# Kernel optimization log

Measured on AMD Instinct MI355X. Metric: run time of the kernel, lower is better.

## Reference

```python
import math
import jax, jax.numpy as jnp
from jax import lax

D_MODEL = 1024
BATCH = 16
SEQ = 2048
DEPTH = 4

GRID_W = 64
CTX_LEN = 256
HEAD_DIM = 64
ROPE_BASE = 10000.0
EPS = 1e-6
Q_BLOCK = 128
N_MOD = 6
D_FF = 4 * D_MODEL
N_EVEN = (DEPTH + 1) // 2
N_ODD = DEPTH // 2

GQA_Q_HEADS = 12
GQA_KV_HEADS = 4
GQA_GROUP = GQA_Q_HEADS // GQA_KV_HEADS
GQA_Q_W = GQA_Q_HEADS * HEAD_DIM
GQA_KV_W = GQA_KV_HEADS * HEAD_DIM
SSM_WIDTH = 256
SSM_GROUP = 16
SSM_GROUPS = SSM_WIDTH // SSM_GROUP
SSM_STATE = 64
SSM_DT_MIN = 0.001
SSM_DT_MAX = 0.1
EVEN_IN_W = GQA_Q_W + 2 * GQA_KV_W + SSM_WIDTH
EVEN_MIX_W = GQA_Q_W + SSM_WIDTH

MLA_HEADS = 8
MLA_Q_RANK = 512
MLA_KV_RANK = 256
MLA_NOPE = 64
MLA_ROPE = 32
MLA_QK = MLA_NOPE + MLA_ROPE
MLA_V = 64
NA_HEADS = 8
NA_W = NA_HEADS * HEAD_DIM
NA_WIN_R = 8
NA_WIN_C = 16
ODD_IN_W = MLA_Q_RANK + MLA_KV_RANK + MLA_ROPE + 3 * NA_W
ODD_MIX_W = MLA_HEADS * MLA_V + NA_W


def rms_norm(x, g):
    xf = x.astype(jnp.float32)
    y = xf * lax.rsqrt(jnp.mean(jnp.square(xf), axis=-1, keepdims=True) + EPS)
    return (y * g.astype(jnp.float32)).astype(x.dtype)


def modulate(x, g, shift, scale):
    return rms_norm(x, g) * (1 + scale) + shift


def axial_rope_tables(n_tokens, rot_dim):
    t = jnp.arange(n_tokens)
    rows = (t // GRID_W).astype(jnp.float32)
    cols = (t % GRID_W).astype(jnp.float32)
    axis_dim = rot_dim // 2
    freqs = ROPE_BASE ** (-jnp.arange(0, axis_dim, 2, dtype=jnp.float32) / axis_dim)
    ang_r = rows[:, None] * freqs
    ang_c = cols[:, None] * freqs
    ang = jnp.concatenate([ang_r, ang_r, ang_c, ang_c], axis=-1)
    return jnp.cos(ang), jnp.sin(ang)


def apply_axial_rope(x, cos, sin):
    xf = x.astype(jnp.float32)
    x1, x2, x3, x4 = jnp.split(xf, 4, axis=-1)
    rot = jnp.concatenate([-x2, x1, -x4, x3], axis=-1)
    return (xf * cos[:, None, :] + rot * sin[:, None, :]).astype(x.dtype)


def blocked_attention(q, k, v, scale):
    b, n = q.shape[:2]
    nb = n // Q_BLOCK
    qb = jnp.swapaxes(q.reshape((b, nb, Q_BLOCK) + q.shape[2:]), 0, 1)

    def one_block(qblk):
        s = jnp.einsum('bqkgd,bskd->bkgqs', qblk, k, preferred_element_type=jnp.float32) * scale
        p = jax.nn.softmax(s, axis=-1).astype(v.dtype)
        return jnp.einsum('bkgqs,bskd->bqkgd', p, v)

    out = lax.map(one_block, qb)
    return jnp.swapaxes(out, 0, 1).reshape((b, n) + out.shape[3:])


def s5_discretize(lam_re, lam_im, log_dt, b_re, b_im):
    f32 = jnp.float32
    lam_re, lam_im = lam_re.astype(f32), lam_im.astype(f32)
    dt = jnp.exp(log_dt.astype(f32))[:, None]
    mag = jnp.exp(lam_re * dt)
    a_re = mag * jnp.cos(lam_im * dt)
    a_im = mag * jnp.sin(lam_im * dt)
    den = jnp.square(lam_re) + jnp.square(lam_im)
    f_re = ((a_re - 1.0) * lam_re + a_im * lam_im) / den
    f_im = (a_im * lam_re - (a_re - 1.0) * lam_im) / den
    b_re, b_im = b_re.astype(f32), b_im.astype(f32)
    bb_re = f_re[..., None] * b_re - f_im[..., None] * b_im
    bb_im = f_re[..., None] * b_im + f_im[..., None] * b_re
    return a_re, a_im, bb_re, bb_im


def _complex_affine_combine(e1, e2):
    a1r, a1i, b1r, b1i = e1
    a2r, a2i, b2r, b2i = e2
    return (a2r * a1r - a2i * a1i, a2r * a1i + a2i * a1r,
            a2r * b1r - a2i * b1i + b2r, a2r * b1i + a2i * b1r + b2i)


def s5_scan(u, a_re, a_im, bb_re, bb_im, h0=None):
    n = u.shape[1]
    bu_re = jnp.einsum('bngp,gsp->bngs', u, bb_re)
    bu_im = jnp.einsum('bngp,gsp->bngs', u, bb_im)
    shape = (1, n) + a_re.shape
    ar = jnp.broadcast_to(a_re, shape)
    ai = jnp.broadcast_to(a_im, shape)
    p_re, p_im, h_re, h_im = lax.associative_scan(_complex_affine_combine, (ar, ai, bu_re, bu_im), axis=1)
    if h0 is not None:
        h0_re, h0_im = h0[0][:, None], h0[1][:, None]
        h_re = h_re + p_re * h0_re - p_im * h0_im
        h_im = h_im + p_re * h0_im + p_im * h0_re
    return h_re, h_im


def s5_readout(h_re, h_im, c_re, c_im):
    return jnp.einsum('bngs,gps->bngp', h_re, c_re) - jnp.einsum('bngs,gps->bngp', h_im, c_im)


def maybe_flip(t, d):
    return t[:, ::-1] if d == 1 else t


def s5_mixer(u_lat, u_ctx, lam_re, lam_im, log_dt, b_re, b_im, c_re, c_im, d_skip, w_glu, b_glu, need_ctx):
    f32 = jnp.float32
    out_dtype = u_lat.dtype

    def grouped(u):
        return u.astype(f32).reshape(u.shape[:2] + (SSM_GROUPS, SSM_GROUP))

    ul, uc = grouped(u_lat), grouped(u_ctx)
    d_g = d_skip.astype(f32).reshape(SSM_GROUPS, SSM_GROUP)
    y_lat = d_g * ul
    y_ctx = d_g * uc if need_ctx else None
    for d in range(2):
        a_re, a_im, bb_re, bb_im = s5_discretize(lam_re[d], lam_im[d], log_dt[d], b_re[d], b_im[d])
        cr, ci = c_re[d].astype(f32), c_im[d].astype(f32)
        hc_re, hc_im = s5_scan(maybe_flip(uc, d), a_re, a_im, bb_re, bb_im)
        hl_re, hl_im = s5_scan(maybe_flip(ul, d), a_re, a_im, bb_re, bb_im, h0=(hc_re[:, -1], hc_im[:, -1]))
        y_lat = y_lat + maybe_flip(s5_readout(hl_re, hl_im, cr, ci), d)
        if need_ctx:
            y_ctx = y_ctx + maybe_flip(s5_readout(hc_re, hc_im, cr, ci), d)
    wg, bg = w_glu.astype(f32), b_glu.astype(f32)

    def glu(y):
        y = jax.nn.gelu(y.reshape(y.shape[:2] + (SSM_WIDTH,)))
        return (y * jax.nn.sigmoid(y @ wg + bg)).astype(out_dtype)

    return glu(y_lat), (glu(y_ctx) if need_ctx else None)


def even_mixer(h_lat, h_ctx, w_in, w_out, g_q, g_k, lam_re, lam_im, log_dt, b_re, b_im, c_re, c_im,
               d_skip, w_glu, b_glu, need_ctx):
    b, n, _ = h_lat.shape
    n_ctx = h_ctx.shape[1]
    cos, sin = axial_rope_tables(n, HEAD_DIM)
    cuts = [GQA_Q_W, GQA_Q_W + GQA_KV_W, GQA_Q_W + 2 * GQA_KV_W]

    def project(h):
        t = h.shape[:2]
        q, k, v, u = jnp.split(h @ w_in, cuts, axis=-1)
        q = rms_norm(q.reshape(t + (GQA_Q_HEADS, HEAD_DIM)), g_q)
        k = rms_norm(k.reshape(t + (GQA_KV_HEADS, HEAD_DIM)), g_k)
        v = v.reshape(t + (GQA_KV_HEADS, HEAD_DIM))
        return q, k, v, u

    def grouped_q(q):
        return q.reshape(q.shape[:2] + (GQA_KV_HEADS, GQA_GROUP, HEAD_DIM))

    q_l, k_l, v_l, u_l = project(h_lat)
    q_c, k_c, v_c, u_c = project(h_ctx)
    q_l = apply_axial_rope(q_l, cos, sin)
    k_l = apply_axial_rope(k_l, cos, sin)
    scale = HEAD_DIM ** -0.5
    att_l = blocked_attention(grouped_q(q_l), jnp.concatenate([k_c, k_l], axis=1),
                              jnp.concatenate([v_c, v_l], axis=1), scale).reshape(b, n, GQA_Q_W)
    ssm_l, ssm_c = s5_mixer(u_l, u_c, lam_re, lam_im, log_dt, b_re, b_im, c_re, c_im, d_skip, w_glu, b_glu, need_ctx)
    out_l = jnp.concatenate([att_l, ssm_l], axis=-1) @ w_out
    out_c = None
    if need_ctx:
        att_c = blocked_attention(grouped_q(q_c), k_c, v_c, scale).reshape(b, n_ctx, GQA_Q_W)
        out_c = jnp.concatenate([att_c, ssm_c], axis=-1) @ w_out
    return out_l, out_c


def neighbourhood_attention(q, k, v, k_ctx, v_ctx, rpb, rows):
    b, n, h, dh = q.shape
    wr = min(NA_WIN_R, rows)
    n_loc = wr * NA_WIN_C
    scale = dh ** -0.5
    kg = k.reshape(b, rows, GRID_W, h, dh)
    vg = v.reshape(b, rows, GRID_W, h, dh)
    qg = jnp.swapaxes(q.reshape(b, rows, GRID_W, h, dh), 0, 1)
    row_start = jnp.clip(jnp.arange(rows) - wr // 2, 0, rows - wr)
    q_col = jnp.arange(GRID_W)
    col_idx = jnp.clip(q_col - NA_WIN_C // 2, 0, GRID_W - NA_WIN_C)[:, None] + jnp.arange(NA_WIN_C)
    col_bias = rpb[:, :, col_idx - q_col[:, None] + (NA_WIN_C - 1)]

    def one_row(args):
        r, q_row = args
        rs = row_start[r]
        kw = lax.dynamic_slice_in_dim(kg, rs, wr, axis=1)[:, :, col_idx]
        vw = lax.dynamic_slice_in_dim(vg, rs, wr, axis=1)[:, :, col_idx]
        bias = jnp.transpose(col_bias[:, rs + jnp.arange(wr) - r + (NA_WIN_R - 1)], (0, 2, 1, 3))
        s_loc = jnp.einsum('bqhd,bjqchd->bhqjc', q_row, kw, preferred_element_type=jnp.float32) * scale + bias
        s_ctx = jnp.einsum('bqhd,bshd->bhqs', q_row, k_ctx, preferred_element_type=jnp.float32) * scale
        s = jnp.concatenate([s_loc.reshape(b, h, GRID_W, n_loc), s_ctx], axis=-1)
        p = jax.nn.softmax(s, axis=-1).astype(v.dtype)
        p_loc = p[..., :n_loc].reshape(b, h, GRID_W, wr, NA_WIN_C)
        return (jnp.einsum('bhqjc,bjqchd->bqhd', p_loc, vw)
                + jnp.einsum('bhqs,bshd->bqhd', p[..., n_loc:], v_ctx))

    out = lax.map(one_row, (jnp.arange(rows), qg))
    return jnp.swapaxes(out, 0, 1).reshape(b, n, h * dh)


def odd_mixer(h_lat, h_ctx, w_in, w_out, g_cq, g_ckv, w_uq, w_ukv, g_mq, g_mk, g_nq, g_nk, rpb, need_ctx):
    b, n, _ = h_lat.shape
    n_ctx = h_ctx.shape[1]
    rows = n // GRID_W
    cos, sin = axial_rope_tables(n, MLA_ROPE)
    c1 = MLA_Q_RANK
    c2 = c1 + MLA_KV_RANK
    c3 = c2 + MLA_ROPE
    cuts = [c1, c2, c3, c3 + NA_W, c3 + 2 * NA_W]

    def project(h):
        t = h.shape[:2]
        cq, ckv, kr, nq, nk, nv = jnp.split(h @ w_in, cuts, axis=-1)
        q = (rms_norm(cq, g_cq) @ w_uq).reshape(t + (MLA_HEADS, MLA_QK))
        kv = (rms_norm(ckv, g_ckv) @ w_ukv).reshape(t + (MLA_HEADS, MLA_NOPE + MLA_V))
        k = jnp.concatenate([kv[..., :MLA_NOPE],
                             jnp.broadcast_to(kr[:, :, None, :], t + (MLA_HEADS, MLA_ROPE))], axis=-1)
        mla = (rms_norm(q, g_mq), rms_norm(k, g_mk), kv[..., MLA_NOPE:])
        na = (rms_norm(nq.reshape(t + (NA_HEADS, HEAD_DIM)), g_nq),
              rms_norm(nk.reshape(t + (NA_HEADS, HEAD_DIM)), g_nk),
              nv.reshape(t + (NA_HEADS, HEAD_DIM)))
        return mla, na

    def rope_tail(t):
# ... rest of the reference not shown
```

## Files before the change

### kernel.hip

```cpp
#include <hip/hip_runtime.h>
#include <hip/hip_cooperative_groups.h>
#include <cstdio>
namespace cg = cooperative_groups;

typedef unsigned short u16;
using bf16x8 = __attribute__((ext_vector_type(8))) short;
using f32x16 = __attribute__((ext_vector_type(16))) float;
using f32x4 = __attribute__((ext_vector_type(4))) float;
typedef __attribute__((ext_vector_type(2))) __bf16 bf2_t;
using u32x4 = __attribute__((ext_vector_type(4))) unsigned;
#define DI __device__ __forceinline__
#define MFMA32(a, b, c) __builtin_amdgcn_mfma_f32_32x32x16_bf16((a), (b), (c), 0, 0, 0)
#define MFMA16(a, b, c) __builtin_amdgcn_mfma_f32_16x16x32_bf16((a), (b), (c), 0, 0, 0)

#ifndef GPROBE
#define GPROBE -1
#endif
#ifndef DUP_MASK
#define DUP_MASK 0
#endif
#define DUPN(bit) (((DUP_MASK) >> (bit)) & 1 ? 2 : 1)
constexpr int NTHR = 256;
constexpr int NLAT = 32768, NTOK = 36864, SP = 2304;
constexpr float EPSF = 1e-6f;
constexpr float LOG2E = 1.4426950408889634f;
constexpr int SMEM_BYTES = 73728;
constexpr int CP = 132;

constexpr size_t SZ_EIN = 1536ull * 1024 * 2, SZ_SQ = 1024ull * 1024 * 2, SZ_OIN = 2432ull * 1024 * 2;
constexpr size_t SZ_UQ = 1024ull * 512 * 2, SZ_UKV = 1024ull * 256 * 2, SZ_GLU = 256ull * 256 * 2;
constexpr size_t OFF_EIN = 0;
constexpr size_t OFF_EOUT = OFF_EIN + 2 * SZ_EIN;
constexpr size_t OFF_OIN = OFF_EOUT + 2 * SZ_SQ;
constexpr size_t OFF_OOUT = OFF_OIN + 2 * SZ_OIN;
constexpr size_t OFF_UQ = OFF_OOUT + 2 * SZ_SQ;
constexpr size_t OFF_UKV = OFF_UQ + 2 * SZ_UQ;
constexpr size_t OFF_GLU = OFF_UKV + 2 * SZ_UKV;
constexpr size_t OFF_FF1 = OFF_GLU + 2 * SZ_GLU;
constexpr size_t OFF_FF2 = OFF_FF1 + 4096ull * 1024 * 2;
constexpr size_t OFF_MODV = OFF_FF2 + 4096ull * 1024 * 2;
constexpr size_t OFF_ROPE = OFF_MODV + 4ull * 17 * 6144 * 4;
constexpr size_t OFF_SA = OFF_ROPE + 16384;
constexpr size_t OFF_SAL = OFF_SA + 4096 * 8;
constexpr size_t OFF_SBB = OFF_SAL + 4096 * 8;
constexpr size_t OFF_BAR = OFF_SBB + 4096ull * 32 * 4;
constexpr size_t OFF_XC = OFF_BAR + 16384;
constexpr size_t OFF_ABUF = OFF_XC + 4096ull * 1024 * 4;
constexpr size_t OFF_R1 = OFF_ABUF + (size_t)NTOK * 1024 * 2;
constexpr size_t E_Q = OFF_R1;
constexpr size_t E_K = E_Q + 16ull * 12 * SP * 64 * 2;
constexpr size_t E_VT = E_K + 16ull * 4 * SP * 64 * 2;
constexpr size_t E_U = E_VT + 16ull * 4 * SP * 64 * 2;
constexpr size_t E_E = E_U + (size_t)NTOK * 256 * 4;
constexpr size_t E_YG = E_E + 16ull * 16 * 2 * 36 * 64 * 8;
constexpr size_t O_CQ = OFF_R1;
constexpr size_t O_CKV = O_CQ + (size_t)NTOK * 512 * 2;
constexpr size_t O_KR = O_CKV + (size_t)NTOK * 256 * 2;
constexpr size_t O_PS = O_KR + (size_t)NTOK * 32 * 4;
constexpr size_t O_NQ = O_PS + (size_t)NTOK * 8 * 4;
constexpr size_t O_NK = O_NQ + 16ull * 8 * SP * 64 * 2;
constexpr size_t O_NVT = O_NK + 16ull * 8 * SP * 64 * 2;
constexpr size_t O_MQ = O_NVT + 16ull * 8 * SP * 64 * 2;
constexpr size_t O_MK = O_MQ + 16ull * 8 * SP * 96 * 2;
constexpr size_t O_MVT = O_MK + 16ull * 8 * SP * 96 * 2;
constexpr size_t O_END = O_MVT + 16ull * 8 * SP * 64 * 2;
constexpr size_t OFF_H = OFF_R1;

struct P {
  const float *x, *c, *ctx, *c_ctx, *w_mod, *b_mod, *g_norm1, *g_norm2, *w_ff1, *w_ff2;
  const float *e_w_in, *e_w_out, *e_g_q, *e_g_k, *lam_re, *lam_im, *log_dt, *b_re, *b_im, *c_re, *c_im, *ssm_d, *w_glu, *b_glu;
  const float *o_w_in, *o_w_out, *g_cq, *g_ckv, *w_uq, *w_ukv, *g_mq, *g_mk, *g_nq, *g_nk, *rpb;
  float* out;
  char* ws;
};

DI unsigned pack2(float a, float b) { bf2_t v; v[0] = (__bf16)a; v[1] = (__bf16)b; return __builtin_bit_cast(unsigned, v); }
DI u16 f2bf(float a) { __bf16 v = (__bf16)a; return __builtin_bit_cast(u16, v); }
DI float bf2f(u16 v) { return __uint_as_float(((unsigned)v) << 16); }
#define GSYNC() do { for (int dd_ = 0; dd_ < DUPN(4); ++dd_) xcd_barrier(xb); } while (0)
DI int otid() { int t = threadIdx.x; asm volatile("" : "+v"(t)); return t; }
DI int tok_row(int b, int pos) { return pos < 256 ? NLAT + b * 256 + pos : b * 2048 + pos - 256; }


#define XB_TMO      128
#define XB_XCNT(j)  (256  + 64 * (j))
#define XB_XSUB(j)  (1280 + 64 * (j))
#define XB_XGEN(j)  (2304 + 64 * (j))
#define XB_TOP      3328
#define XB_TOPGEN   3392
#define XCD_BAR_WORDS 3456
#define XB_SPIN_CAP (1u << 22)
#define LAS __attribute__((address_space(3)))
DI unsigned xb_ld(unsigned* p) { return __hip_atomic_load(p, __ATOMIC_RELAXED, __HIP_MEMORY_SCOPE_AGENT); }
DI unsigned xb_add(unsigned* p, unsigned v) { return __hip_atomic_fetch_add(p, v, __ATOMIC_RELAXED, __HIP_MEMORY_SCOPE_AGENT); }
DI unsigned xb_xcc_id() { return (unsigned)__builtin_amdgcn_s_getreg((3 << 11) | 20) & 0xFu; }
#define XB_SPIN(cond, bar) do { unsigned _sp = 0; while (cond) { __builtin_amdgcn_s_sleep(1); \
    if ((++_sp & 255u) == 0u) { if (xb_ld(&(bar)[XB_TMO])) break; if (_sp > XB_SPIN_CAP) { atomicAdd(&(bar)[XB_TMO], 1u); break; } } } } while (0)
struct XcdBarrier { unsigned* bar; unsigned x; volatile LAS unsigned* st; };
DI XcdBarrier xcd_barrier_post(unsigned* bar, volatile LAS unsigned* st) {
// ... 143 lines not shown
      float lre = p.lam_re[idx], lim = p.lam_im[idx];
      float dt = expf(p.log_dt[idx >> 6]);
      float mag = expf(lre * dt);
      float are = mag * cosf(lim * dt), aim = mag * sinf(lim * dt);
      float den = lre * lre + lim * lim;
      float fre = ((are - 1.f) * lre + aim * lim) / den;
      float fim = (aim * lre - (are - 1.f) * lim) / den;
      SA[idx] = make_float2(are, aim);
      float pr = are, pi = aim;
#pragma unroll
      for (int q = 0; q < 6; ++q) { float nr = pr * pr - pi * pi, ni = 2.f * pr * pi; pr = nr; pi = ni; }
      SAL[idx] = make_float2(pr, pi);
#pragma unroll
      for (int q = 0; q < 16; ++q) {
        float br = p.b_re[(size_t)idx * 16 + q], bi = p.b_im[(size_t)idx * 16 + q];
        SBB[(size_t)idx * 32 + q] = fre * br - fim * bi;
        SBB[(size_t)idx * 32 + 16 + q] = fre * bi + fim * br;
      }
    }
  }
  for (int t = gridDim.x - 1 - blockIdx.x; t < 3424; t += gridDim.x) {
    int j = t / 1712, r = t % 1712;
    if (r < 384) tr_tile(p.e_w_in + (size_t)j * 1024 * 1536, 1024, 1536, 1536, 0, nullptr, (u16*)(p.ws + OFF_EIN + j * SZ_EIN), r, smem);
    else if (r < 640) tr_tile(p.e_w_out + (size_t)j * 1024 * 1024, 1024, 1024, 1024, 0, nullptr, (u16*)(p.ws + OFF_EOUT + j * SZ_SQ), r - 384, smem);
    else if (r < 1248) tr_tile(p.o_w_in + (size_t)j * 1024 * 2336, 1024, 2336, 2432, 1, nullptr, (u16*)(p.ws + OFF_OIN + j * SZ_OIN), r - 640, smem);
    else if (r < 1504) tr_tile(p.o_w_out + (size_t)j * 1024 * 1024, 1024, 1024, 1024, 0, nullptr, (u16*)(p.ws + OFF_OOUT + j * SZ_SQ), r - 1248, smem);
    else if (r < 1632) tr_tile(p.w_uq + (size_t)j * 512 * 768, 512, 768, 1024, 2, p.g_cq + j * 512, (u16*)(p.ws + OFF_UQ + j * SZ_UQ), r - 1504, smem);
    else if (r < 1696) tr_tile(p.w_ukv + (size_t)j * 256 * 1024, 256, 1024, 1024, 0, p.g_ckv + j * 256, (u16*)(p.ws + OFF_UKV + j * SZ_UKV), r - 1632, smem);
    else tr_tile(p.w_glu + (size_t)j * 256 * 256, 256, 256, 256, 0, nullptr, (u16*)(p.ws + OFF_GLU + j * SZ_GLU), r - 1696, smem);
  }
}

DI void norm_phase(const float* __restrict__ xl, const float* __restrict__ xc, const float* __restrict__ g,
                           const float* __restrict__ modl, int shift_i, int scale_i, int nrows, u16* __restrict__ dst) {
  const int tid_ = otid();
  const int lane = tid_ & 63;
  const int gw = blockIdx.x * 4 + (tid_ >> 6);
  for (int R = gw; R < nrows; R += gridDim.x * 4) {
    const float* src = R < NLAT ? xl + (size_t)R * 1024 : xc + (size_t)(R - NLAT) * 1024;
    const int mrow = R < NLAT ? (R >> 11) : 16;
    float4 v[4];
    float ss = 0.f;
#pragma unroll
    for (int i = 0; i < 4; ++i) {
      v[i] = *(const float4*)(src + lane * 4 + 256 * i);
      ss += v[i].x * v[i].x + v[i].y * v[i].y + v[i].z * v[i].z + v[i].w * v[i].w;
    }
#pragma unroll
    for (int o = 32; o >= 1; o >>= 1) ss += __shfl_xor(ss, o);
    const float rstd = rsqrtf(ss * (1.f / 1024.f) + EPSF);
    const float* sh = modl + (size_t)mrow * 6144 + shift_i * 1024;
    const float* sc = modl + (size_t)mrow * 6144 + scale_i * 1024;
#pragma unroll
    for (int i = 0; i < 4; ++i) {
      int col = lane * 4 + 256 * i;
      float4 gg = *(const float4*)(g + col), s4 = *(const float4*)(sh + col), c4 = *(const float4*)(sc + col);
      float y0 = v[i].x * rstd * gg.x * (1.f + c4.x) + s4.x;
      float y1 = v[i].y * rstd * gg.y * (1.f + c4.y) + s4.y;
      float y2 = v[i].z * rstd * gg.z * (1.f + c4.z) + s4.z;
      float y3 = v[i].w * rstd * gg.w * (1.f + c4.w) + s4.w;
      uint2 o2; o2.x = pack2(y0, y1); o2.y = pack2(y2, y3);
      *(uint2*)(dst + (size_t)R * 1024 + col) = o2;
    }
  }
}

enum { EPI_EVEN_IN = 0, EPI_ODD_IN, EPI_UQ, EPI_UKV, EPI_GLU, EPI_RESID, EPI_RELU2 };

struct EpiArgs {
  int j;
  const float* gate;
  const float* src_lat; const float* src_ctx; float* dst_lat; float* dst_ctx;
};

DI void store16(u16* dst, const float* y) {
  uint4 a, b;
  a.x = pack2(y[0], y[1]); a.y = pack2(y[2], y[3]); a.z = pack2(y[4], y[5]); a.w = pack2(y[6], y[7]);
  b.x = pack2(y[8], y[9]); b.y = pack2(y[10], y[11]); b.z = pack2(y[12], y[13]); b.w = pack2(y[14], y[15]);
  *(uint4*)dst = a; *(uint4*)(dst + 8) = b;
}
DI void load16(const float* s, float* v) {
#pragma unroll
  for (int q = 0; q < 4; ++q) { float4 t = *(const float4*)(s + 4 * q); v[4 * q] = t.x; v[4 * q + 1] = t.y; v[4 * q + 2] = t.z; v[4 * q + 3] = t.w; }
}

DI void epi_head64(const P& p, const float* Cs, int b, int pos0, bool isctx, const float* __restrict__ g, bool rope,
                   u16* __restrict__ dstbase, int H, int head0) {
  const int tid = otid(), sub = tid & 7, hh = sub >> 2, jq = sub & 3;
  const float* rt = (const float*)(p.ws + OFF_ROPE);
#pragma unroll 1
  for (int pass = 0; pass < 4; ++pass) {
    const int row = pass * 32 + (tid >> 3);
    float v[16], pv[16];
    load16(Cs + row * CP + 16 * sub, v);
    float ss = 0.f;
#pragma unroll
    for (int i = 0; i < 16; ++i) ss += v[i] * v[i];
    ss += __shfl_xor(ss, 1); ss += __shfl_xor(ss, 2);
    const float rs = rsqrtf(ss * (1.f / 64.f) + EPSF);
#pragma unroll
    for (int i = 0; i < 16; ++i) v[i] = v[i] * rs * g[16 * jq + i];
    const int pos = pos0 + row;
    if (rope && !isctx) {
      load16(Cs + row * CP + 16 * (sub ^ 1), pv);
      const int lp = pos - 256;
// ... 11 lines not shown
}

DI void epi_vt(const float* Cs, int b, int pos0, u16* __restrict__ dstbase, int H, int head0, int c0, int ncols, float mul_unused) {
  const int tid = otid();
  const int cl = tid % ncols, tg = tid / ncols, ngrp = NTHR / ncols;
  const int col = c0 + cl;
  const int head = head0 + (cl >> 6), d = cl & 63;
  u16* drow = dstbase + (((size_t)b * H + head) * 64 + d) * SP + pos0;
  for (int tk = tg; tk < 16; tk += ngrp) {
    float y[8];
#pragma unroll
    for (int e = 0; e < 8; ++e) y[e] = Cs[(tk * 8 + e) * CP + col];
    uint4 a; a.x = pack2(y[0], y[1]); a.y = pack2(y[2], y[3]); a.z = pack2(y[4], y[5]); a.w = pack2(y[6], y[7]);
    *(uint4*)(drow + tk * 8) = a;
  }
}

template <int EPI>
DI void epilogue(const P& p, const EpiArgs& ea, float* Cs, int mtile, int ntile) {
  const int tid = otid();
  const int m0 = mtile * 128, n0 = ntile * 128;
  const bool isctx = m0 >= NLAT;
  const int b = isctx ? ((m0 - NLAT) >> 8) : (m0 >> 11);
  const int pos0 = isctx ? ((m0 - NLAT) & 255) : 256 + (m0 & 2047);
  const int mrow = isctx ? 16 : b;
  char* ws = p.ws;
  if (EPI == EPI_RESID) {
    const int c4 = (tid & 31) * 4;
    const int n = n0 + c4;
    const int R0 = m0 + (tid >> 5);
    const float* src = (isctx ? ea.src_ctx + (size_t)(R0 - NLAT) * 1024 : ea.src_lat + (size_t)R0 * 1024) + n;
    float* dst = (isctx ? ea.dst_ctx + (size_t)(R0 - NLAT) * 1024 : ea.dst_lat + (size_t)R0 * 1024) + n;
    const float4 gv = *(const float4*)(ea.gate + (size_t)mrow * 6144 + n);
    float4 xv[16];
#pragma unroll
    for (int pass = 0; pass < 16; ++pass) xv[pass] = *(const float4*)(src + (size_t)pass * 8 * 1024);
#pragma unroll
    for (int pass = 0; pass < 16; ++pass) {
      const int row = pass * 8 + (tid >> 5);
      float4 a = *(const float4*)(Cs + row * CP + c4);
      float4 o; o.x = xv[pass].x + gv.x * a.x; o.y = xv[pass].y + gv.y * a.y; o.z = xv[pass].z + gv.z * a.z; o.w = xv[pass].w + gv.w * a.w;
      *(float4*)(dst + (size_t)pass * 8 * 1024) = o;
    }
  } else if (EPI == EPI_RELU2 || EPI == EPI_GLU) {
    const int c4 = (tid & 31) * 4;
    const int n = n0 + c4;
#pragma unroll 4
    for (int pass = 0; pass < 16; ++pass) {
      const int row = pass * 8 + (tid >> 5);
      const int R = m0 + row;
      float4 a = *(const float4*)(Cs + row * CP + c4);
      if (EPI == EPI_RELU2) {
        float r0 = fmaxf(a.x, 0.f), r1 = fmaxf(a.y, 0.f), r2 = fmaxf(a.z, 0.f), r3 = fmaxf(a.w, 0.f);
        uint2 o; o.x = pack2(r0 * r0, r1 * r1); o.y = pack2(r2 * r2, r3 * r3);
        *(uint2*)((u16*)(ws + OFF_H) + (size_t)R * 4096 + n) = o;
      } else {
        const u16* yg = (const u16*)(ws + E_YG) + (size_t)R * 256 + n;
        uint2 yv = *(const uint2*)yg;
        float4 bg = *(const float4*)(p.b_glu + ea.j * 256 + n);
        float y0 = __uint_as_float(yv.x << 16), y1 = __uint_as_float(yv.x & 0xffff0000u);
        float y2 = __uint_as_float(yv.y << 16), y3 = __uint_as_float(yv.y & 0xffff0000u);
        float o0 = y0 / (1.f + __expf(-(a.x + bg.x))), o1 = y1 / (1.f + __expf(-(a.y + bg.y)));
        float o2 = y2 / (1.f + __expf(-(a.z + bg.z))), o3 = y3 / (1.f + __expf(-(a.w + bg.w)));
        uint2 o; o.x = pack2(o0, o1); o.y = pack2(o2, o3);
        *(uint2*)((u16*)(ws + OFF_ABUF) + (size_t)R * 1024 + 768 + n) = o;
      }
    }
  } else if (EPI == EPI_EVEN_IN) {
    if (ntile < 6) epi_head64(p, Cs, b, pos0, isctx, p.e_g_q + ea.j * 64, true, (u16*)(ws + E_Q), 12, ntile * 2);
    else if (ntile < 8) epi_head64(p, Cs, b, pos0, isctx, p.e_g_k + ea.j * 64, true, (u16*)(ws + E_K), 4, (ntile - 6) * 2);
    else if (ntile < 10) epi_vt(Cs, b, pos0, (u16*)(ws + E_VT), 4, (ntile - 8) * 2, 0, 128, 1.f);
    else {
      const int c4 = (tid & 31) * 4;
      float* U = (float*)(ws + E_U);
      for (int pass = 0; pass < 16; ++pass) {
// ... 97 lines not shown
          const int R = m0 + tk * 8 + e;
          float2 ps = *(const float2*)(PS + (size_t)R * 8 + 4);
          float rstd = rsqrtf((ps.x + ps.y) * (1.f / 256.f) + EPSF);
          y[e] = Cs[(tk * 8 + e) * CP + 64 + cl] * rstd;
        }
        uint4 a; a.x = pack2(y[0], y[1]); a.y = pack2(y[2], y[3]); a.z = pack2(y[4], y[5]); a.w = pack2(y[6], y[7]);
        *(uint4*)(drow + tk * 8) = a;
      }
    }
  }
}

template <int EPI, int PROBE = 0>
DI void gemm_phase(const P& p, const u16* __restrict__ A, const u16* __restrict__ Bt, int K, int mt, int ntn, int band,
                           const EpiArgs& ea, char* smem) {
  const int tid = otid(), lane = tid & 63, w = tid >> 6, wm = w >> 1, wn = w & 1, r = lane & 31, h = lane >> 5;
  u16* As = (u16*)smem;
  u16* Bs = As + 2 * 9216;
  float* Cs = (float*)smem;
  const int total = mt * ntn;
  const int mper = mt >> 3;
  const int nk = K >> 6;
  const int lrow = tid >> 3, lkc = (tid & 7) * 8;
  for (int t = blockIdx.x; t < total; t += gridDim.x) {
    const int xcd = t & 7, L = t >> 3;
    const int bandsz = band * ntn;
    const int bi = L / bandsz, rr = L - bi * bandsz;
    const int full = (ntn >> 3) * (band * 8);
    int mi_, ni_;
    if (rr < full) { int ch = rr / (band * 8); int wv = rr - ch * (band * 8); mi_ = wv % band; ni_ = ch * 8 + wv / band; }
    else { int r2 = rr - full; mi_ = r2 % band; ni_ = (ntn >> 3) * 8 + r2 / band; }
    const int mtile = xcd * mper + bi * band + mi_;
    const int ntile = ni_;
    const u16* Ag = A + (size_t)(mtile * 128 + lrow) * K + lkc;
    const u16* Bg = Bt + (size_t)(ntile * 128 + lrow) * K + lkc;
    f32x16 acc[2][2];
#pragma unroll
    for (int a = 0; a < 2; ++a)
#pragma unroll
      for (int c = 0; c < 2; ++c)
#pragma unroll
        for (int i = 0; i < 16; ++i) acc[a][c][i] = 0.f;
    uint4 ra0_0, ra0_1, ra0_2, ra0_3, rb0_0, rb0_1, rb0_2, rb0_3, ra1_0, ra1_1, ra1_2, ra1_3, rb1_0, rb1_1, rb1_2, rb1_3;
    uint4 ra2_0, ra2_1, ra2_2, ra2_3, rb2_0, rb2_1, rb2_2, rb2_3;
#define G_LD1(S, i, kt_) ra##S##_##i = *(const uint4*)(Ag + (size_t)(32 * i) * K + (kt_) * 64); rb##S##_##i = *(const uint4*)(Bg + (size_t)(32 * i) * K + (kt_) * 64);
#define G_LOAD(S, kt_) { G_LD1(S, 0, kt_) G_LD1(S, 1, kt_) G_LD1(S, 2, kt_) G_LD1(S, 3, kt_) }
#define L_ST1(S, i, buf_) *(uint4*)(As + (buf_) * 9216 + (lrow + 32 * i) * 72 + lkc) = ra##S##_##i; *(uint4*)(Bs + (buf_) * 9216 + (lrow + 32 * i) * 72 + lkc) = rb##S##_##i;
#define L_STORE(S, buf_) { L_ST1(S, 0, buf_) L_ST1(S, 1, buf_) L_ST1(S, 2, buf_) L_ST1(S, 3, buf_) }
#define G_COMPUTE(buf_) { \
      const u16* as = As + (buf_) * 9216 + (wm * 64 + r) * 72 + h * 8; \
      const u16* bs = Bs + (buf_) * 9216 + (wn * 64 + r) * 72 + h * 8; \
      _Pragma("unroll") for (int kk = 0; kk < 4; ++kk) { \
        bf16x8 a0 = *(const bf16x8*)(as + kk * 16), a1 = *(const bf16x8*)(as + 32 * 72 + kk * 16); \
        bf16x8 b0 = *(const bf16x8*)(bs + kk * 16), b1 = *(const bf16x8*)(bs + 32 * 72 + kk * 16); \
        acc[0][0] = MFMA32(a0, b0, acc[0][0]); acc[0][1] = MFMA32(a0, b1, acc[0][1]); \
        acc[1][0] = MFMA32(a1, b0, acc[1][0]); acc[1][1] = MFMA32(a1, b1, acc[1][1]); } }
#define LDFRAG(P_, kk) P_##a0 = *(const bf16x8*)(as_ + (kk) * 16); P_##a1 = *(const bf16x8*)(as_ + 32 * 72 + (kk) * 16); \
                       P_##b0 = *(const bf16x8*)(bs_ + (kk) * 16); P_##b1 = *(const bf16x8*)(bs_ + 32 * 72 + (kk) * 16);
#define MFMA4(P_) acc[0][0] = MFMA32(P_##a0, P_##b0, acc[0][0]); acc[0][1] = MFMA32(P_##a0, P_##b1, acc[0][1]); \
                  acc[1][0] = MFMA32(P_##a1, P_##b0, acc[1][0]); acc[1][1] = MFMA32(P_##a1, P_##b1, acc[1][1]);
#define G_PIPE(buf_, SNEXT, nbuf_, dost_) { \
      const u16* as_ = As + (buf_) * 9216 + (wm * 64 + r) * 72 + h * 8; \
      const u16* bs_ = Bs + (buf_) * 9216 + (wn * 64 + r) * 72 + h * 8; \
      bf16x8 f_a0, f_a1, f_b0, f_b1, g_a0, g_a1, g_b0, g_b1; \
      LDFRAG(f_, 0) \
      LDFRAG(g_, 1) \
      __builtin_amdgcn_sched_barrier(0); \
      MFMA4(f_) if (dost_) { L_ST1(SNEXT, 0, nbuf_) } \
      __builtin_amdgcn_sched_barrier(0); \
      LDFRAG(f_, 2) \
      MFMA4(g_) if (dost_) { L_ST1(SNEXT, 1, nbuf_) } \
      __builtin_amdgcn_sched_barrier(0); \
      LDFRAG(g_, 3) \
      MFMA4(f_) if (dost_) { L_ST1(SNEXT, 2, nbuf_) } \
      __builtin_amdgcn_sched_barrier(0); \
      MFMA4(g_) if (dost_) { L_ST1(SNEXT, 3, nbuf_) } }
#define G_COMPUTE_NOLDS() { \
      _Pragma("unroll") for (int kk = 0; kk < 4; ++kk) { \
        acc[0][0] = MFMA32(pa0, pb0, acc[0][0]); acc[0][1] = MFMA32(pa0, pb1, acc[0][1]); \
        acc[1][0] = MFMA32(pa1, pb0, acc[1][0]); acc[1][1] = MFMA32(pa1, pb1, acc[1][1]); } }
    bf16x8 pa0 = *(const bf16x8*)(As + r * 72 + h * 8), pa1 = *(const bf16x8*)(As + (32 + r) * 72 + h * 8);
    bf16x8 pb0 = *(const bf16x8*)(Bs + r * 72 + h * 8), pb1 = *(const bf16x8*)(Bs + (32 + r) * 72 + h * 8);
    (void)pa0; (void)pa1; (void)pb0; (void)pb1;
    G_LOAD(0, 0);
    G_LOAD(1, 1);
    if (nk > 2) { G_LOAD(2, 2); }
    L_STORE(0, 0);
    __syncthreads();
#define G_STEP(SCUR, SNEXT, kt_) { \
      const int kq_ = (kt_); \
      if (PROBE < 1 && kq_ + 3 < nk) { G_LOAD(SCUR, kq_ + 3); } \
      if (PROBE == 0) { const bool st_ = kq_ + 1 < nk; G_PIPE(kq_ & 1, SNEXT, (kq_ + 1) & 1, st_) } \
      else { if (PROBE < 3) { G_COMPUTE(kq_ & 1); } else { G_COMPUTE_NOLDS(); } \
      if (PROBE < 2 && kq_ + 1 < nk) { L_STORE(SNEXT, (kq_ + 1) & 1); } } \
      __syncthreads(); }
    for (int kt = 0; kt < nk; kt += 3) {
      G_STEP(0, 1, kt);
      if (kt + 1 < nk) G_STEP(1, 2, kt + 1);
      if (kt + 2 < nk) G_STEP(2, 0, kt + 2);
    }
#pragma unroll
    for (int a = 0; a < 2; ++a)
#pragma unroll
      for (int c = 0; c < 2; ++c)
#pragma unroll
        for (int i = 0; i < 16; ++i)
          Cs[(wm * 64 + a * 32 + (i & 3) + 8 * (i >> 2) + 4 * h) * CP + wn * 64 + c * 32 + r] = acc[a][c][i];
    __syncthreads();
    epilogue<EPI>(p, ea, Cs, mtile, ntile);
    __syncthreads();
  }
}

template <int DQK, bool NA>
DI void attn_phase(const u16* __restrict__ Q, const u16* __restrict__ Kb, const u16* __restrict__ Vt, int HQ, int HK,
                           float scale, u16* __restrict__ mix, int coloff, bool do_ctx, const float* __restrict__ rpb, char* smem) {
  constexpr int KP = DQK + 8;
  constexpr int NKK = DQK / 16;
  constexpr int KCH = DQK / 32;
  const int tid = otid(), lane = tid & 63, w = tid >> 6, r = lane & 31, h = lane >> 5;
  u16* Ks = (u16*)smem;
  u16* Vs = (u16*)(smem + 13312);
  float* rpbs = (float*)(smem + 22528);
  const int grp_heads = HQ / HK;
  const int nqb = 16 + (do_ctx ? 2 : 0);
  const int upg = grp_heads * nqb;
  const int total = 16 * HK * upg;
  const float sl2 = scale * LOG2E;
  for (int u = blockIdx.x; u < total; u += gridDim.x) {
    const int xcd = u & 7, L = u >> 3;
    const int grp = (L / upg) * 8 + xcd, wi = L % upg;
    const int b = grp / HK, hk = grp % HK;
    const int hq = hk * grp_heads + wi / nqb, qb = wi % nqb;
    const bool lat = qb < 16;
    const int qpos0 = lat ? 256 + 128 * qb : 128 * (qb - 16);
    int ntiles = lat ? 36 : 4;
    int rs0 = 0, rw = 0, rsw = 0;
    if (NA && lat) {
      int r0 = 2 * qb;
      rs0 = min(max(r0 - 4, 0), 24);
// ... 255 lines not shown
    __syncthreads();
#pragma unroll
    for (int i = 0; i < 8; ++i) {
      int idx = tid + 256 * i; int gi = idx >> 10, lt = (idx >> 4) & 63, pp = idx & 15;
      const char* w0 = smem + (2 * gi) * 12544; const char* w1 = smem + (2 * gi + 1) * 12544;
      const int gg = gp * 2 + gi;
      float y = ((const float*)(w0 + 8448))[lt * 16 + pp] + ((const float*)(w1 + 8448))[lt * 16 + pp]
              + p.ssm_d[j * 256 + 16 * gg + pp] * ((const float*)w0)[lt * 16 + pp];
      float t = 0.7978845608028654f * (y + 0.044715f * y * y * y);
      float ge = 0.5f * y * (1.f + tanhf(t));
      int row = tok_row(b, 64 * Pc + lt);
      YG[(size_t)row * 256 + 16 * gg + pp] = f2bf(ge);
    }
    __syncthreads();
  }
}

__global__ void __launch_bounds__(NTHR, 2) fwd_megakernel(P p) {
  __shared__ __attribute__((aligned(16))) char smem[SMEM_BYTES];
  cg::grid_group grid = cg::this_grid();
  char* ws = p.ws;
  float* XC = (float*)(ws + OFF_XC);
  u16* ABUF = (u16*)(ws + OFF_ABUF);
  const float* modv = (const float*)(ws + OFF_MODV);

  __shared__ uint4 xb_words;
  unsigned* barw = (unsigned*)(ws + OFF_BAR);
  if (threadIdx.x == 0) xb_words = make_uint4(0u, 0u, 0u, 0u);
  if (blockIdx.x == 0) { for (int i = threadIdx.x; i < XCD_BAR_WORDS; i += NTHR) barw[i] = 0u; }
  for (int dd = 0; dd < DUPN(3); ++dd) prologue(p, smem);
  grid.sync();
  XcdBarrier xb = xcd_barrier_post(barw, (volatile LAS unsigned*)&xb_words);

  for (int layer = 0; layer < 4; ++layer) {
    const int j = layer >> 1;
    const bool need_ctx = layer < 3;
    const float* xs_lat = layer == 0 ? p.x : p.out;
    const float* xs_ctx = layer == 0 ? p.ctx : XC;
    const float* modl = modv + (size_t)layer * 17 * 6144;
    EpiArgs ea;
    ea.j = j; ea.gate = modl + 2 * 1024; ea.src_lat = xs_lat; ea.src_ctx = xs_ctx; ea.dst_lat = p.out; ea.dst_ctx = XC;

    for (int dd = 0; dd < DUPN(3); ++dd) norm_phase(xs_lat, xs_ctx, p.g_norm1 + layer * 1024, modl, 0, 1, NTOK, ABUF);
    for (int dd = 0; dd < DUPN(3); ++dd) ff_convert(p, layer, smem);
    GSYNC();

    if ((layer & 1) == 0) {
      for (int dd = 0; dd < DUPN(0); ++dd) gemm_phase<EPI_EVEN_IN>(p, ABUF, (const u16*)(ws + OFF_EIN + j * SZ_EIN), 1024, 288, 12, 6, ea, smem);
      GSYNC();
      for (int dd = 0; dd < DUPN(2); ++dd) s5_pass1(p, j, smem);
      for (int dd = 0; dd < DUPN(1); ++dd) attn_phase<64, false>((const u16*)(ws + E_Q), (const u16*)(ws + E_K), (const u16*)(ws + E_VT), 12, 4, 0.125f, ABUF, 0, need_ctx, nullptr, smem);
      GSYNC();
      for (int dd = 0; dd < DUPN(2); ++dd) s5_pass2(p, j, smem);
      GSYNC();
      for (int dd = 0; dd < DUPN(0); ++dd) gemm_phase<EPI_GLU>(p, (const u16*)(ws + E_YG), (const u16*)(ws + OFF_GLU + j * SZ_GLU), 256, 288, 2, 6, ea, smem);
      GSYNC();
    } else {
      for (int dd = 0; dd < DUPN(0); ++dd) gemm_phase<EPI_ODD_IN>(p, ABUF, (const u16*)(ws + OFF_OIN + j * SZ_OIN), 1024, 288, 19, 6, ea, smem);
      GSYNC();
      for (int dd = 0; dd < DUPN(0); ++dd) gemm_phase<EPI_UQ>(p, (const u16*)(ws + O_CQ), (const u16*)(ws + OFF_UQ + j * SZ_UQ), 512, 288, 8, 6, ea, smem);
      for (int dd = 0; dd < DUPN(0); ++dd) gemm_phase<EPI_UKV>(p, (const u16*)(ws + O_CKV), (const u16*)(ws + OFF_UKV + j * SZ_UKV), 256, 288, 8, 6, ea, smem);
      for (int dd = 0; dd < DUPN(1); ++dd) attn_phase<64, true>((const u16*)(ws + O_NQ), (const u16*)(ws + O_NK), (const u16*)(ws + O_NVT), 8, 8, 0.125f, ABUF, 512, need_ctx,
                           p.rpb + (size_t)j * 8 * 465, smem);
      GSYNC();
      for (int dd = 0; dd < DUPN(1); ++dd) attn_phase<96, false>((const u16*)(ws + O_MQ), (const u16*)(ws + O_MK), (const u16*)(ws + O_MVT), 8, 8, 0.10206207261596577f, ABUF, 0,
                            need_ctx, nullptr, smem);
      GSYNC();
    }
    const int mt = need_ctx ? 288 : 256;
    const int band = need_ctx ? 6 : 8;
    gemm_phase<EPI_RESID>(p, ABUF, (const u16*)(ws + ((layer & 1) ? OFF_OOUT : OFF_EOUT) + j * SZ_SQ), 1024, mt, 8, band, ea, smem);
    GSYNC();
    for (int dd = 0; dd < DUPN(3); ++dd) norm_phase(p.out, XC, p.g_norm2 + layer * 1024, modl, 3, 4, need_ctx ? NTOK : NLAT, ABUF);
    GSYNC();
    for (int dd = 0; dd < DUPN(0); ++dd) gemm_phase<EPI_RELU2>(p, ABUF, (const u16*)(ws + OFF_FF1), 1024, mt, 32, band, ea, smem);
    GSYNC();
    ea.gate = modl + 5 * 1024; ea.src_lat = p.out; ea.src_ctx = XC;
    gemm_phase<EPI_RESID>(p, (const u16*)(ws + OFF_H), (const u16*)(ws + OFF_FF2), 4096, mt, 8, band, ea, smem);
    GSYNC();
  }
  if (GPROBE >= 0) {
    EpiArgs ed{}; ed.j = 0;
    gemm_phase<EPI_RELU2, (GPROBE < 0 ? 0 : GPROBE)>(p, (const u16*)(ws + OFF_ABUF), (const u16*)(ws + OFF_FF1), 1024, 288, 32, 6, ed, smem);
  }
}

extern "C" void kernel_launch(void* const* d_in, const int* in_sizes, int n_in, void* d_out, int out_size, void* d_ws, size_t ws_size,
                              hipStream_t stream) {
  static int grid_blocks = 0;
  if (!grid_blocks) {
    int dev = 0, cus = 0, per_cu = 0;
    hipGetDevice(&dev);
    hipDeviceGetAttribute(&cus, hipDeviceAttributeMultiprocessorCount, dev);
    hipOccupancyMaxActiveBlocksPerMultiprocessor(&per_cu, fwd_megakernel, NTHR, 0);
    if (per_cu > 2) per_cu = 2;
    if (per_cu < 1) per_cu = 1;
    grid_blocks = cus * per_cu;
    grid_blocks &= ~7;
  }
  P p{};
  const float** f = (const float**)&p;
  for (int i = 0; i < 35; ++i) f[i] = (const float*)d_in[i];
  p.out = (float*)d_out;
  p.ws = (char*)d_ws;
  void* args[] = {&p};
  hipError_t e = hipLaunchCooperativeKernel((void*)fwd_megakernel, dim3(grid_blocks), dim3(NTHR), args, 0, stream);
  if (e != hipSuccess) fprintf(stderr, "cooperative launch failed: %s (grid %d)\n", hipGetErrorString(e), grid_blocks);
}
```

Measured before the change: 8.802 ms.

## Fuse RMSNorm+adaLN into GEMM epilogues via deferred rstd and precomputed shift·W

Removes the standalone norm phases and their grid syncs. The residual epilogue now writes the partial sum-of-squares and the gamma·(1+scale)-scaled bf16 activation. The following projection GEMM applies the per-row rsqrt and adds a precomputed shift·W bias (sw_items) in its store. The GEMM main loop is also changed from a triple-buffered register prefetch to a double-buffered one, and ff_convert and the shift-weight work move into phases that already exist. The risks are bf16 rounding of the un-normalized activation before rstd is applied, extra workspace, and different GEMM pipelining depth.

```diff
diff --git a/kernel.hip b/kernel.hip
--- a/kernel.hip
+++ b/kernel.hip
@@ -24,7 +24,7 @@
 constexpr int NLAT = 32768, NTOK = 36864, SP = 2304;
 constexpr float EPSF = 1e-6f;
 constexpr float LOG2E = 1.4426950408889634f;
-constexpr int SMEM_BYTES = 73728;
+constexpr int SMEM_BYTES = 73728 + 512;
 constexpr int CP = 132;
 
 constexpr size_t SZ_EIN = 1536ull * 1024 * 2, SZ_SQ = 1024ull * 1024 * 2, SZ_OIN = 2432ull * 1024 * 2;
@@ -44,7 +44,10 @@
 constexpr size_t OFF_SAL = OFF_SA + 4096 * 8;
 constexpr size_t OFF_SBB = OFF_SAL + 4096 * 8;
 constexpr size_t OFF_BAR = OFF_SBB + 4096ull * 32 * 4;
-constexpr size_t OFF_XC = OFF_BAR + 16384;
+constexpr size_t OFF_PSN = OFF_BAR + 16384;
+constexpr size_t OFF_SW1 = OFF_PSN + 36864ull * 8 * 4;
+constexpr size_t OFF_SW2 = OFF_SW1 + 4ull * 17 * 2560 * 4;
+constexpr size_t OFF_XC = OFF_SW2 + 4ull * 17 * 4096 * 4;
 constexpr size_t OFF_ABUF = OFF_XC + 4096ull * 1024 * 4;
 constexpr size_t OFF_R1 = OFF_ABUF + (size_t)NTOK * 1024 * 2;
 constexpr size_t E_Q = OFF_R1;
@@ -65,6 +68,9 @@
 constexpr size_t O_MVT = O_MK + 16ull * 8 * SP * 96 * 2;
 constexpr size_t O_END = O_MVT + 16ull * 8 * SP * 64 * 2;
 constexpr size_t OFF_H = OFF_R1;
+constexpr size_t OFF_XG2 = OFF_H + (size_t)NTOK * 4096 * 2;
+constexpr size_t WS_END = OFF_XG2 + (size_t)NTOK * 1024 * 2;
+static_assert(WS_END <= 536870912ull, "workspace map exceeds 512 MiB");
 
 struct P {
   const float *x, *c, *ctx, *c_ctx, *w_mod, *b_mod, *g_norm1, *g_norm2, *w_ff1, *w_ff2;
@@ -274,7 +280,7 @@
 }
 
 DI void norm_phase(const float* __restrict__ xl, const float* __restrict__ xc, const float* __restrict__ g,
-                           const float* __restrict__ modl, int shift_i, int scale_i, int nrows, u16* __restrict__ dst) {
+                           const float* __restrict__ modl, int shift_i, int scale_i, int nrows, u16* __restrict__ dst, float* __restrict__ psn) {
   const int tid_ = otid();
   const int lane = tid_ & 63;
   const int gw = blockIdx.x * 4 + (tid_ >> 6);
@@ -290,19 +296,50 @@
     }
 #pragma unroll
     for (int o = 32; o >= 1; o >>= 1) ss += __shfl_xor(ss, o);
-    const float rstd = rsqrtf(ss * (1.f / 1024.f) + EPSF);
-    const float* sh = modl + (size_t)mrow * 6144 + shift_i * 1024;
+    if (lane < 8) psn[(size_t)R * 8 + lane] = lane == 0 ? ss : 0.f;
     const float* sc = modl + (size_t)mrow * 6144 + scale_i * 1024;
 #pragma unroll
     for (int i = 0; i < 4; ++i) {
       int col = lane * 4 + 256 * i;
-      float4 gg = *(const float4*)(g + col), s4 = *(const float4*)(sh + col), c4 = *(const float4*)(sc + col);
-      float y0 = v[i].x * rstd * gg.x * (1.f + c4.x) + s4.x;
-      float y1 = v[i].y * rstd * gg.y * (1.f + c4.y) + s4.y;
-      float y2 = v[i].z * rstd * gg.z * (1.f + c4.z) + s4.z;
-      float y3 = v[i].w * rstd * gg.w * (1.f + c4.w) + s4.w;
+      float4 gg = *(const float4*)(g + col), c4 = *(const float4*)(sc + col);
+      float y0 = v[i].x * gg.x * (1.f + c4.x);
+      float y1 = v[i].y * gg.y * (1.f + c4.y);
+      float y2 = v[i].z * gg.z * (1.f + c4.z);
+      float y3 = v[i].w * gg.w * (1.f + c4.w);
       uint2 o2; o2.x = pack2(y0, y1); o2.y = pack2(y2, y3);
       *(uint2*)(dst + (size_t)R * 1024 + col) = o2;
+    }
+  }
+}
+
+DI void sw_items(const float* __restrict__ shift, const u16* __restrict__ Wt, int N, float* __restrict__ out, int ostride) {
+  const int tid_ = otid();
+  const int lane = tid_ & 63;
+  const int gw = blockIdx.x * 4 + (tid_ >> 6);
+  for (int n = gw; n < N; n += gridDim.x * 4) {
+    const uint4 w0 = *(const uint4*)(Wt + (size_t)n * 1024 + lane * 16);
+    const uint4 w1 = *(const uint4*)(Wt + (size_t)n * 1024 + lane * 16 + 8);
+    float wf[16];
+    wf[0] = __uint_as_float(w0.x << 16); wf[1] = __uint_as_float(w0.x & 0xffff0000u);
+    wf[2] = __uint_as_float(w0.y << 16); wf[3] = __uint_as_float(w0.y & 0xffff0000u);
+    wf[4] = __uint_as_float(w0.z << 16); wf[5] = __uint_as_float(w0.z & 0xffff0000u);
+    wf[6] = __uint_as_float(w0.w << 16); wf[7] = __uint_as_float(w0.w & 0xffff0000u);
+    wf[8] = __uint_as_float(w1.x << 16); wf[9] = __uint_as_float(w1.x & 0xffff0000u);
+    wf[10] = __uint_as_float(w1.y << 16); wf[11] = __uint_as_float(w1.y & 0xffff0000u);
+    wf[12] = __uint_as_float(w1.z << 16); wf[13] = __uint_as_float(w1.z & 0xffff0000u);
+    wf[14] = __uint_as_float(w1.w << 16); wf[15] = __uint_as_float(w1.w & 0xffff0000u);
+#pragma unroll 1
+    for (int bb = 0; bb < 17; ++bb) {
+      const float* sp = shift + (size_t)bb * 6144 + lane * 16;
+      float acc = 0.f;
+#pragma unroll
+      for (int q = 0; q < 4; ++q) {
+        float4 t = *(const float4*)(sp + 4 * q);
+        acc += t.x * wf[4 * q] + t.y * wf[4 * q + 1] + t.z * wf[4 * q + 2] + t.w * wf[4 * q + 3];
+      }
+#pragma unroll
+      for (int o = 32; o >= 1; o >>= 1) acc += __shfl_xor(acc, o);
+      if (lane == 0) out[(size_t)bb * ostride + n] = acc;
     }
   }
 }
@@ -313,6 +350,9 @@
   int j;
   const float* gate;
   const float* src_lat; const float* src_ctx; float* dst_lat; float* dst_ctx;
+  const float* sw; int sw_stride;
+  u16* xg_dst;
+  const float* ng; const float* nscale;
 };
 
 DI void store16(u16* dst, const float* y) {
@@ -390,6 +430,11 @@
     const float* src = (isctx ? ea.src_ctx + (size_t)(R0 - NLAT) * 1024 : ea.src_lat + (size_t)R0 * 1024) + n;
     float* dst = (isctx ? ea.dst_ctx + (size_t)(R0 - NLAT) * 1024 : ea.dst_lat + (size_t)R0 * 1024) + n;
     const float4 gv = *(const float4*)(ea.gate + (size_t)mrow * 6144 + n);
+    float4 gmv = make_float4(0.f, 0.f, 0.f, 0.f);
+    if (ea.ng) {
+      float4 g4 = *(const float4*)(ea.ng + n), s4 = *(const float4*)(ea.nscale + (size_t)mrow * 6144 + n);
+      gmv.x = g4.x * (1.f + s4.x); gmv.y = g4.y * (1.f + s4.y); gmv.z = g4.z * (1.f + s4.z); gmv.w = g4.w * (1.f + s4.w);
+    }
     float4 xv[16];
 #pragma unroll
     for (int pass = 0; pass < 16; ++pass) xv[pass] = *(const float4*)(src + (size_t)pass * 8 * 1024);
@@ -399,6 +444,15 @@
       float4 a = *(const float4*)(Cs + row * CP + c4);
       float4 o; o.x = xv[pass].x + gv.x * a.x; o.y = xv[pass].y + gv.y * a.y; o.z = xv[pass].z + gv.z * a.z; o.w = xv[pass].w + gv.w * a.w;
       *(float4*)(dst + (size_t)pass * 8 * 1024) = o;
+      if (ea.ng) {
+        float ss = o.x * o.x + o.y * o.y + o.z * o.z + o.w * o.w;
+#pragma unroll
+        for (int q = 16; q >= 1; q >>= 1) ss += __shfl_xor(ss, q);
+        const int R = m0 + row;
+        if ((tid & 31) == 0) ((float*)(ws + OFF_PSN))[(size_t)R * 8 + ntile] = ss;
+        uint2 xo; xo.x = pack2(o.x * gmv.x, o.y * gmv.y); xo.y = pack2(o.z * gmv.z, o.w * gmv.w);
+        *(uint2*)(ea.xg_dst + (size_t)R * 1024 + n) = xo;
+      }
     }
   } else if (EPI == EPI_RELU2 || EPI == EPI_GLU) {
     const int c4 = (tid & 31) * 4;
@@ -562,6 +616,13 @@
     else { int r2 = rr - full; mi_ = r2 % band; ni_ = (ntn >> 3) * 8 + r2 / band; }
     const int mtile = xcd * mper + bi * band + mi_;
     const int ntile = ni_;
+    constexpr bool AFF = (EPI == EPI_EVEN_IN || EPI == EPI_ODD_IN || EPI == EPI_RELU2);
+    float* rsb = (float*)(smem + 73728);
+    if (AFF && tid < 128) {
+      const float* ps = (const float*)(p.ws + OFF_PSN) + (size_t)(mtile * 128 + tid) * 8;
+      float4 p0 = *(const float4*)ps, p1 = *(const float4*)(ps + 4);
+      rsb[tid] = rsqrtf((p0.x + p0.y + p0.z + p0.w + p1.x + p1.y + p1.z + p1.w) * (1.f / 1024.f) + EPSF);
+    }
     const u16* Ag = A + (size_t)(mtile * 128 + lrow) * K + lkc;
     const u16* Bg = Bt + (size_t)(ntile * 128 + lrow) * K + lkc;
     f32x16 acc[2][2];
@@ -572,7 +633,6 @@
 #pragma unroll
         for (int i = 0; i < 16; ++i) acc[a][c][i] = 0.f;
     uint4 ra0_0, ra0_1, ra0_2, ra0_3, rb0_0, rb0_1, rb0_2, rb0_3, ra1_0, ra1_1, ra1_2, ra1_3, rb1_0, rb1_1, rb1_2, rb1_3;
-    uint4 ra2_0, ra2_1, ra2_2, ra2_3, rb2_0, rb2_1, rb2_2, rb2_3;
 #define G_LD1(S, i, kt_) ra##S##_##i = *(const uint4*)(Ag + (size_t)(32 * i) * K + (kt_) * 64); rb##S##_##i = *(const uint4*)(Bg + (size_t)(32 * i) * K + (kt_) * 64);
 #define G_LOAD(S, kt_) { G_LD1(S, 0, kt_) G_LD1(S, 1, kt_) G_LD1(S, 2, kt_) G_LD1(S, 3, kt_) }
 #define L_ST1(S, i, buf_) *(uint4*)(As + (buf_) * 9216 + (lrow + 32 * i) * 72 + lkc) = ra##S##_##i; *(uint4*)(Bs + (buf_) * 9216 + (lrow + 32 * i) * 72 + lkc) = rb##S##_##i;
@@ -614,28 +674,38 @@
     (void)pa0; (void)pa1; (void)pb0; (void)pb1;
     G_LOAD(0, 0);
     G_LOAD(1, 1);
-    if (nk > 2) { G_LOAD(2, 2); }
     L_STORE(0, 0);
     __syncthreads();
-#define G_STEP(SCUR, SNEXT, kt_) { \
-      const int kq_ = (kt_); \
-      if (PROBE < 1 && kq_ + 3 < nk) { G_LOAD(SCUR, kq_ + 3); } \
-      if (PROBE == 0) { const bool st_ = kq_ + 1 < nk; G_PIPE(kq_ & 1, SNEXT, (kq_ + 1) & 1, st_) } \
-      else { if (PROBE < 3) { G_COMPUTE(kq_ & 1); } else { G_COMPUTE_NOLDS(); } \
-      if (PROBE < 2 && kq_ + 1 < nk) { L_STORE(SNEXT, (kq_ + 1) & 1); } } \
-      __syncthreads(); }
-    for (int kt = 0; kt < nk; kt += 3) {
-      G_STEP(0, 1, kt);
-      if (kt + 1 < nk) G_STEP(1, 2, kt + 1);
-      if (kt + 2 < nk) G_STEP(2, 0, kt + 2);
-    }
-#pragma unroll
-    for (int a = 0; a < 2; ++a)
-#pragma unroll
-      for (int c = 0; c < 2; ++c)
-#pragma unroll
-        for (int i = 0; i < 16; ++i)
-          Cs[(wm * 64 + a * 32 + (i & 3) + 8 * (i >> 2) + 4 * h) * CP + wn * 64 + c * 32 + r] = acc[a][c][i];
+    for (int kt = 0; kt < nk; kt += 2) {
+      if (kt + 2 < nk) { G_LOAD(0, kt + 2); }
+      { G_PIPE(0, 1, 1, true) }
+      __syncthreads();
+      if (kt + 3 < nk) { G_LOAD(1, kt + 3); }
+      { const bool st_ = kt + 2 < nk; G_PIPE(1, 0, 0, st_) }
+      __syncthreads();
+    }
+    if (AFF) {
+      const int mrow_ = (mtile * 128 >= NLAT) ? 16 : ((mtile * 128) >> 11);
+#pragma unroll
+      for (int c = 0; c < 2; ++c) {
+        const float swc = ea.sw[(size_t)mrow_ * ea.sw_stride + ntile * 128 + wn * 64 + c * 32 + r];
+#pragma unroll
+        for (int a = 0; a < 2; ++a)
+#pragma unroll
+          for (int i = 0; i < 16; ++i) {
+            const int row = wm * 64 + a * 32 + (i & 3) + 8 * (i >> 2) + 4 * h;
+            Cs[row * CP + wn * 64 + c * 32 + r] = acc[a][c][i] * rsb[row] + swc;
+          }
+      }
+    } else {
+#pragma unroll
+      for (int a = 0; a < 2; ++a)
+#pragma unroll
+        for (int c = 0; c < 2; ++c)
+#pragma unroll
+          for (int i = 0; i < 16; ++i)
+            Cs[(wm * 64 + a * 32 + (i & 3) + 8 * (i >> 2) + 4 * h) * CP + wn * 64 + c * 32 + r] = acc[a][c][i];
+    }
     __syncthreads();
     epilogue<EPI>(p, ea, Cs, mtile, ntile);
     __syncthreads();
@@ -957,26 +1027,37 @@
   grid.sync();
   XcdBarrier xb = xcd_barrier_post(barw, (volatile LAS unsigned*)&xb_words);
 
+  float* PSN = (float*)(ws + OFF_PSN);
+  float* SW1 = (float*)(ws + OFF_SW1);
+  float* SW2 = (float*)(ws + OFF_SW2);
+  norm_phase(p.x, p.ctx, p.g_norm1, modv, 0, 1, NTOK, ABUF, PSN);
+  for (int l = 0; l < 4; ++l) {
+    const int jj = l >> 1;
+    if (l & 1) sw_items(modv + (size_t)l * 17 * 6144, (const u16*)(ws + OFF_OIN + jj * SZ_OIN), 2432, SW1 + (size_t)l * 17 * 2560, 2560);
+    else sw_items(modv + (size_t)l * 17 * 6144, (const u16*)(ws + OFF_EIN + jj * SZ_EIN), 1536, SW1 + (size_t)l * 17 * 2560, 2560);
+  }
+  GSYNC();
+
   for (int layer = 0; layer < 4; ++layer) {
     const int j = layer >> 1;
     const bool need_ctx = layer < 3;
     const float* xs_lat = layer == 0 ? p.x : p.out;
     const float* xs_ctx = layer == 0 ? p.ctx : XC;
     const float* modl = modv + (size_t)layer * 17 * 6144;
-    EpiArgs ea;
+    EpiArgs ea{};
     ea.j = j; ea.gate = modl + 2 * 1024; ea.src_lat = xs_lat; ea.src_ctx = xs_ctx; ea.dst_lat = p.out; ea.dst_ctx = XC;
-
-    for (int dd = 0; dd < DUPN(3); ++dd) norm_phase(xs_lat, xs_ctx, p.g_norm1 + layer * 1024, modl, 0, 1, NTOK, ABUF);
-    for (int dd = 0; dd < DUPN(3); ++dd) ff_convert(p, layer, smem);
-    GSYNC();
+    ea.sw = SW1 + (size_t)layer * 17 * 2560; ea.sw_stride = 2560;
+    ea.ng = p.g_norm2 + layer * 1024; ea.nscale = modl + 4 * 1024; ea.xg_dst = (u16*)(ws + OFF_XG2);
 
     if ((layer & 1) == 0) {
       for (int dd = 0; dd < DUPN(0); ++dd) gemm_phase<EPI_EVEN_IN>(p, ABUF, (const u16*)(ws + OFF_EIN + j * SZ_EIN), 1024, 288, 12, 6, ea, smem);
       GSYNC();
       for (int dd = 0; dd < DUPN(2); ++dd) s5_pass1(p, j, smem);
       for (int dd = 0; dd < DUPN(1); ++dd) attn_phase<64, false>((const u16*)(ws + E_Q), (const u16*)(ws + E_K), (const u16*)(ws + E_VT), 12, 4, 0.125f, ABUF, 0, need_ctx, nullptr, smem);
+      ff_convert(p, layer, smem);
       GSYNC();
       for (int dd = 0; dd < DUPN(2); ++dd) s5_pass2(p, j, smem);
+      sw_items(modl + 3 * 1024, (const u16*)(ws + OFF_FF1), 4096, SW2 + (size_t)layer * 17 * 4096, 4096);
       GSYNC();
       for (int dd = 0; dd < DUPN(0); ++dd) gemm_phase<EPI_GLU>(p, (const u16*)(ws + E_YG), (const u16*)(ws + OFF_GLU + j * SZ_GLU), 256, 288, 2, 6, ea, smem);
       GSYNC();
@@ -987,20 +1068,23 @@
       for (int dd = 0; dd < DUPN(0); ++dd) gemm_phase<EPI_UKV>(p, (const u16*)(ws + O_CKV), (const u16*)(ws + OFF_UKV + j * SZ_UKV), 256, 288, 8, 6, ea, smem);
       for (int dd = 0; dd < DUPN(1); ++dd) attn_phase<64, true>((const u16*)(ws + O_NQ), (const u16*)(ws + O_NK), (const u16*)(ws + O_NVT), 8, 8, 0.125f, ABUF, 512, need_ctx,
                            p.rpb + (size_t)j * 8 * 465, smem);
+      ff_convert(p, layer, smem);
       GSYNC();
       for (int dd = 0; dd < DUPN(1); ++dd) attn_phase<96, false>((const u16*)(ws + O_MQ), (const u16*)(ws + O_MK), (const u16*)(ws + O_MVT), 8, 8, 0.10206207261596577f, ABUF, 0,
                             need_ctx, nullptr, smem);
+      sw_items(modl + 3 * 1024, (const u16*)(ws + OFF_FF1), 4096, SW2 + (size_t)layer * 17 * 4096, 4096);
       GSYNC();
     }
     const int mt = need_ctx ? 288 : 256;
     const int band = need_ctx ? 6 : 8;
     gemm_phase<EPI_RESID>(p, ABUF, (const u16*)(ws + ((layer & 1) ? OFF_OOUT : OFF_EOUT) + j * SZ_SQ), 1024, mt, 8, band, ea, smem);
     GSYNC();
-    for (int dd = 0; dd < DUPN(3); ++dd) norm_phase(p.out, XC, p.g_norm2 + layer * 1024, modl, 3, 4, need_ctx ? NTOK : NLAT, ABUF);
-    GSYNC();
-    for (int dd = 0; dd < DUPN(0); ++dd) gemm_phase<EPI_RELU2>(p, ABUF, (const u16*)(ws + OFF_FF1), 1024, mt, 32, band, ea, smem);
+    ea.sw = SW2 + (size_t)layer * 17 * 4096; ea.sw_stride = 4096;
+    for (int dd = 0; dd < DUPN(0); ++dd) gemm_phase<EPI_RELU2>(p, (const u16*)(ws + OFF_XG2), (const u16*)(ws + OFF_FF1), 1024, mt, 32, band, ea, smem);
     GSYNC();
     ea.gate = modl + 5 * 1024; ea.src_lat = p.out; ea.src_ctx = XC;
+    ea.ng = layer < 3 ? p.g_norm1 + (layer + 1) * 1024 : nullptr; ea.xg_dst = ABUF;
+    ea.nscale = modv + (size_t)(layer + 1) * 17 * 6144 + 1 * 1024;
     gemm_phase<EPI_RESID>(p, (const u16*)(ws + OFF_H), (const u16*)(ws + OFF_FF2), 4096, mt, 8, band, ea, smem);
     GSYNC();
   }
```

Result: no change. 8.690 ms (-1.3%).
